# Kernel tuning notes

Hardware: AMD Instinct MI355X
Metric: run time of the kernel (lower is better)

The kernel has to match this reference:

```python
"""One inference step (DEPTH layers) of a hybrid decoder with parallel head groups.

Each layer (shared residual stream, sandwich RMSNorm around every sub-layer):
  h = x + 1/2 * postnorm(SwiGLU_1(prenorm(x)))                 # macaron half-step FFN
  n = prenorm(h);  [b_a | c_a | h_a | u | v] = n @ W_in       # ONE combined input projection
    group A (short gated conv, 8 channel groups x 64):  y_a = b_a * causal_dwconv3(c_a * h_a)
    group B (chunked gMLP spatial gating, 8 heads x 64): y_b = u * (tril(W_s[h]) @ rmsnorm(v) + b_s[h])
                                                          over 128-position chunks
  h = h + postnorm(concat(rmsnorm(y_a), rmsnorm(y_b)) @ W_out)  # ONE output projection
  h = h + 1/2 * postnorm(SwiGLU_2(prenorm(h)))
  h = h + norm(sigmoid(h @ W_pg) * (p[i] @ W_pp))              # per-layer input embedding

Inputs:
  x_prompt (BATCH, SEQ, D_MODEL), x_sample (DEC_BATCH, DEC_SEQ, D_MODEL)
  p_prompt (DEPTH, BATCH, SEQ, PLE_DIM), p_sample (DEPTH, DEC_BATCH, DEC_SEQ, PLE_DIM)
  state_conv (DEPTH, DEC_BATCH, CONV_K-1, CONV_DIM): last 2 conv-input rows (c_a*h_a) of each running sequence
  weights stacked with a leading DEPTH axis.
The chunk mixer needs no state input: PAST_LEN is a multiple of CHUNK, so the sample tokens begin a new chunk.

Output tuple:
  y_prompt           (BATCH, SEQ, D_MODEL)
  y_sample           (DEC_BATCH, DEC_SEQ, D_MODEL)
  new_conv_prompt    (DEPTH, BATCH, CONV_K-1, CONV_DIM)
  new_conv_sample    (DEPTH, DEC_BATCH, CONV_K-1, CONV_DIM)
  chunk_v_prompt     (DEPTH, BATCH, n_cur(SEQ), HEADS_B, HEAD_DIM_B)        normalised v rows of the current chunk
  chunk_v_sample     (DEPTH, DEC_BATCH, n_cur(DEC_SEQ), HEADS_B, HEAD_DIM_B)
  with n_cur(L) = ((L - 1) % CHUNK) + 1.
"""
import jax, jax.numpy as jnp
from jax import lax

D_MODEL = 1024
BATCH = 8
SEQ = 2048
DEPTH = 1
DEC_BATCH = 128
DEC_SEQ = 8

MIX_WIDTH = D_MODEL
CONV_DIM = MIX_WIDTH // 2
CONV_K = 3
HEADS_B = 8
HEAD_DIM_B = (MIX_WIDTH - CONV_DIM) // HEADS_B
CHUNK_DIM = HEADS_B * HEAD_DIM_B
CHUNK = 128
D_FF = ((8 * D_MODEL // 3 + 127) // 128) * 128
PLE_DIM = 256
IN_COLS = 3 * CONV_DIM + 2 * CHUNK_DIM
EPS = 1e-6


def rmsnorm(x, g):
    xf = x.astype(jnp.float32)
    y = xf * lax.rsqrt(jnp.mean(xf * xf, axis=-1, keepdims=True) + EPS)
    return (y * g.astype(jnp.float32)).astype(x.dtype)


def swiglu(x, w_gate, w_up, w_down):
    return (jax.nn.silu(x @ w_gate) * (x @ w_up)) @ w_down


def causal_dwconv(prev, z, w):
    L = z.shape[1]
    full = jnp.concatenate([prev, z], axis=1)
    y = sum(w[k] * full[:, k:k + L] for k in range(CONV_K))
    return y, full[:, full.shape[1] - (CONV_K - 1):]


def chunk_spatial_mix(v, w_s, b_s):
    B, L, H, D = v.shape
    n_chunks = -(-L // CHUNK)
    pad = n_chunks * CHUNK - L
    vp = jnp.pad(v, ((0, 0), (0, pad), (0, 0), (0, 0))).reshape(B, n_chunks, CHUNK, H, D)
    causal = jnp.tril(jnp.ones((CHUNK, CHUNK), dtype=bool))
    wm = jnp.where(causal[None], w_s, jnp.zeros_like(w_s))
    out = jnp.einsum('hts,bcshd->bcthd', wm, vp) + b_s.T[None, None, :, :, None]
    return out.reshape(B, n_chunks * CHUNK, H, D)[:, :L]


def layer(x, p_emb, conv_prev,
          ffn1_pre_g, ffn1_post_g, ffn1_w_gate, ffn1_w_up, ffn1_w_down,
          mix_pre_g, mix_post_g, w_in, conv_w, v_norm_g, w_s, b_s, out_g_a, out_g_b, w_out,
          ffn2_pre_g, ffn2_post_g, ffn2_w_gate, ffn2_w_up, ffn2_w_down,
          ple_w_gate, ple_w_proj, ple_post_g):
    B, L, _ = x.shape
    h = x + 0.5 * rmsnorm(swiglu(rmsnorm(x, ffn1_pre_g), ffn1_w_gate, ffn1_w_up, ffn1_w_down), ffn1_post_g)
    n = rmsnorm(h, mix_pre_g)
    proj = n @ w_in
    o = 0
    b_a = proj[..., o:o + CONV_DIM]; o += CONV_DIM
    c_a = proj[..., o:o + CONV_DIM]; o += CONV_DIM
    h_a = proj[..., o:o + CONV_DIM]; o += CONV_DIM
    u = proj[..., o:o + CHUNK_DIM]; o += CHUNK_DIM
    v = proj[..., o:o + CHUNK_DIM]
    conv_out, new_conv = causal_dwconv(conv_prev, c_a * h_a, conv_w)
    y_a = b_a * conv_out
    v_n = rmsnorm(v.reshape(B, L, HEADS_B, HEAD_DIM_B), v_norm_g)
    mixed = chunk_spatial_mix(v_n, w_s, b_s)
    y_b = (u.reshape(B, L, HEADS_B, HEAD_DIM_B) * mixed).reshape(B, L, CHUNK_DIM)
    n_cur = ((L - 1) % CHUNK) + 1
    v_cur = v_n[:, L - n_cur:]
    y = jnp.concatenate([rmsnorm(y_a, out_g_a), rmsnorm(y_b, out_g_b)], axis=-1) @ w_out
    h = h + rmsnorm(y, mix_post_g)
    h = h + 0.5 * rmsnorm(swiglu(rmsnorm(h, ffn2_pre_g), ffn2_w_gate, ffn2_w_up, ffn2_w_down), ffn2_post_g)
    gate = jax.nn.sigmoid(h @ ple_w_gate)
    h = h + rmsnorm(gate * (p_emb @ ple_w_proj), ple_post_g)
    return h, new_conv, v_cur


def setup_inputs(seed: int = 0) -> dict:
    key = jax.random.key(seed)
    ks = iter(jax.random.split(key, 40))
    f32 = jnp.float32

    def nrm(shape, scale):
        return jax.random.normal(next(ks), shape, f32) * scale

    def gain(shape):
        return 1.0 + 0.05 * jax.random.normal(next(ks), shape, f32)

    d = {}
    d["x_prompt"] = nrm((BATCH, SEQ, D_MODEL), 1.0)
    d["x_sample"] = nrm((DEC_BATCH, DEC_SEQ, D_MODEL), 1.0)
    d["p_prompt"] = nrm((DEPTH, BATCH, SEQ, PLE_DIM), 1.0)
    d["p_sample"] = nrm((DEPTH, DEC_BATCH, DEC_SEQ, PLE_DIM), 1.0)
    d["state_conv"] = nrm((DEPTH, DEC_BATCH, CONV_K - 1, CONV_DIM), 1.0)
    d["ffn1_pre_g"] = gain((DEPTH, D_MODEL))
    d["ffn1_post_g"] = gain((DEPTH, D_MODEL))
    d["ffn1_w_gate"] = nrm((DEPTH, D_MODEL, D_FF), D_MODEL ** -0.5)
    d["ffn1_w_up"] = nrm((DEPTH, D_MODEL, D_FF), D_MODEL ** -0.5)
    d["ffn1_w_down"] = nrm((DEPTH, D_FF, D_MODEL), D_FF ** -0.5)
    d["mix_pre_g"] = gain((DEPTH, D_MODEL))
    d["mix_post_g"] = gain((DEPTH, D_MODEL))
    d["w_in"] = nrm((DEPTH, D_MODEL, IN_COLS), D_MODEL ** -0.5)
    d["conv_w"] = nrm((DEPTH, CONV_K, CONV_DIM), CONV_K ** -0.5)
    d["v_norm_g"] = gain((DEPTH, HEADS_B, HEAD_DIM_B))
    d["w_s"] = nrm((DEPTH, HEADS_B, CHUNK, CHUNK), CHUNK ** -0.5)
    d["b_s"] = 1.0 + nrm((DEPTH, HEADS_B, CHUNK), 0.1)
    d["out_g_a"] = gain((DEPTH, CONV_DIM))
    d["out_g_b"] = gain((DEPTH, CHUNK_DIM))
    d["w_out"] = nrm((DEPTH, MIX_WIDTH, D_MODEL), MIX_WIDTH ** -0.5)
    d["ffn2_pre_g"] = gain((DEPTH, D_MODEL))
    d["ffn2_post_g"] = gain((DEPTH, D_MODEL))
    d["ffn2_w_gate"] = nrm((DEPTH, D_MODEL, D_FF), D_MODEL ** -0.5)
    d["ffn2_w_up"] = nrm((DEPTH, D_MODEL, D_FF), D_MODEL ** -0.5)
    d["ffn2_w_down"] = nrm((DEPTH, D_FF, D_MODEL), D_FF ** -0.5)
    d["ple_w_gate"] = nrm((DEPTH, D_MODEL, D_MODEL), D_MODEL ** -0.5)
    d["ple_w_proj"] = nrm((DEPTH, PLE_DIM, D_MODEL), PLE_DIM ** -0.5)
    d["ple_post_g"] = gain((DEPTH, D_MODEL))
    return d


def reference(x_prompt, x_sample, p_prompt, p_sample, state_conv,
              ffn1_pre_g, ffn1_post_g, ffn1_w_gate, ffn1_w_up, ffn1_w_down,
              mix_pre_g, mix_post_g, w_in, conv_w, v_norm_g, w_s, b_s, out_g_a, out_g_b, w_out,
              ffn2_pre_g, ffn2_post_g, ffn2_w_gate, ffn2_w_up, ffn2_w_down,
              ple_w_gate, ple_w_proj, ple_post_g):
    hp, hs = x_prompt, x_sample
    conv_p_list, conv_s_list, vp_list, vs_list = [], [], [], []
    for i in range(DEPTH):
        w = (ffn1_pre_g[i], ffn1_post_g[i], ffn1_w_gate[i], ffn1_w_up[i], ffn1_w_down[i],
             mix_pre_g[i], mix_post_g[i], w_in[i], conv_w[i], v_norm_g[i], w_s[i], b_s[i],
             out_g_a[i], out_g_b[i], w_out[i],
             ffn2_pre_g[i], ffn2_post_g[i], ffn2_w_gate[i], ffn2_w_up[i], ffn2_w_down[i],
             ple_w_gate[i], ple_w_proj[i], ple_post_g[i])
        zeros_prev = jnp.zeros((hp.shape[0], CONV_K - 1, CONV_DIM), hp.dtype)
        hp, conv_p, v_p = layer(hp, p_prompt[i], zeros_prev, *w)
        hs, conv_s, v_s = layer(hs, p_sample[i], state_conv[i].astype(hs.dtype), *w)
        conv_p_list.append(conv_p)
        conv_s_list.append(conv_s)
        vp_list.append(v_p)
        vs_list.append(v_s)
    new_conv_prompt = jnp.stack(conv_p_list)
    new_conv_sample = jnp.stack(conv_s_list)
    chunk_v_prompt = jnp.stack(vp_list)
    chunk_v_sample = jnp.stack(vs_list)
    return (hp, hs, new_conv_prompt, new_conv_sample, chunk_v_prompt, chunk_v_sample)
```

## Files before the change

kernel.hip:

```cpp
#include <hip/hip_runtime.h>
#include <hip/hip_cooperative_groups.h>
#include <cstdio>
#include <cstdint>
namespace cg = cooperative_groups;
#define MK_DUP 0u
namespace pg8 {
#define PG8_LAS __attribute__((address_space(3)))
typedef unsigned short bf16_t;
typedef short bf16x8 __attribute__((ext_vector_type(8)));
typedef float f32x4 __attribute__((ext_vector_type(4)));
typedef unsigned u32x4 __attribute__((ext_vector_type(4)));
constexpr int BM = 256, BK = 64, HALF = 128, HTB = HALF * BK * 2  , STAGE_BYTES = 8 * HTB, NXCD = 8, WGM = 8;

__host__ __device__ __forceinline__ int lds_byte(int r, int c) { const int st = (r >> 4) * 2 + (c >> 5), rr = r & 15, cc = c & 31, ob = rr * 64 + cc * 2; return st * 1024 + (ob ^ (((ob >> 9) & 1) << 5)); }
__host__ __device__ __forceinline__ void stage_rc(int b, int& R, int& C) { const int st = b / 1024, sb = b % 1024, swz = sb ^ (((sb >> 9) & 1) << 5); R = (st >> 1) * 16 + swz / 64; C = (st & 1) * 32 + (swz % 64) / 2; }
__host__ __device__ __forceinline__ int perm32(int rho) { const int n = rho >> 4, i = rho & 15; return 8 * (i >> 2) + 4 * n + (i & 3); }

struct Unit { int pm, pn, ks; };
struct Gemm { const bf16_t* A; const bf16_t* Bt; int ld, K; };

struct StaticOrder {
    int nM, nN, nwg, G, c;
    __host__ __device__ void init(int M, int N, int G_, int c_) { nM = M / BM; nN = N / BM; nwg = nM * nN; G = G_; c = c_; }
    __host__ __device__ bool next(int i, Unit& u) const {
// ... 7 lines not shown
};
struct SubOrder {
    int pm0, npm, nN, nsl, G, c;
    __host__ __device__ bool next(int i, Unit& u) const {
        const int L = i * G + c; if (c < 0 || L >= npm * nN * nsl) return false;
        const int t = L / nsl; u.ks = L - t * nsl; u.pn = t % nN; u.pm = pm0 + t / nN; return true;
    }
    __device__ __forceinline__ void a_ready(const Unit&) const {}
    __device__ __forceinline__ void done(const Unit&) const {}
};
typedef unsigned u32x2 __attribute__((ext_vector_type(2)));

__device__ __forceinline__ unsigned cvt_pk_bf16(float lo, float hi) { unsigned r; asm("v_cvt_pk_bf16_f32 %0, %1, %2" : "=v"(r) : "v"(lo), "v"(hi)); return r; }
__device__ __forceinline__ float sigmoid_f(float x) { return __builtin_amdgcn_rcpf(1.0f + __builtin_amdgcn_exp2f(x * -1.44269504089f)); }

struct EpiF32 {
    static constexpr bool PERM = false, AFTER_DRAIN = false;
    float* C; int ldc;
    __device__ __forceinline__ void operator()(const f32x4 (&acc)[2][2][4][2], const Unit& u, int wr, int wc, int fr, int fq) const {
        const int row0 = u.pm * BM + wr * 64 + fr, col0 = u.pn * BM + wc * 32 + 4 * fq;
#pragma unroll
        for (int ai = 0; ai < 2; ++ai)
#pragma unroll
            for (int m = 0; m < 4; ++m) { float* rowp = C + (size_t)(row0 + ai * HALF + m * 16) * ldc + col0;
#pragma unroll
                for (int bj = 0; bj < 2; ++bj)
#pragma unroll
                    for (int n = 0; n < 2; ++n) *(f32x4*)(rowp + bj * HALF + n * 16) = acc[ai][bj][m][n]; }
    }
};
struct EpiPle {
    static constexpr bool PERM = false, AFTER_DRAIN = false;
    bf16_t* T; const float* P; int ldc;
    __device__ __forceinline__ void operator()(const f32x4 (&acc)[2][2][4][2], const Unit& u, int wr, int wc, int fr, int fq) const {
        const int row0 = u.pm * BM + wr * 64 + fr, col0 = u.pn * BM + wc * 32 + 4 * fq;
#pragma unroll
        for (int ai = 0; ai < 2; ++ai)
#pragma unroll
            for (int m = 0; m < 4; ++m) { const size_t off = (size_t)(row0 + ai * HALF + m * 16) * ldc + col0;
#pragma unroll
                for (int bj = 0; bj < 2; ++bj)
#pragma unroll
                    for (int n = 0; n < 2; ++n) { const f32x4 p = *(const f32x4*)(P + off + bj * HALF + n * 16); const f32x4 a = acc[ai][bj][m][n];
                        u32x2 w; w.x = cvt_pk_bf16(sigmoid_f(a.x) * p.x, sigmoid_f(a.y) * p.y); w.y = cvt_pk_bf16(sigmoid_f(a.z) * p.z, sigmoid_f(a.w) * p.w);
                        *(u32x2*)(T + off + bj * HALF + n * 16) = w; } }
    }
};
struct EpiF32Slab {
    static constexpr bool PERM = false, AFTER_DRAIN = false;
    float* base0; float* base1; int n0; int pm0;
    __device__ __forceinline__ void operator()(const f32x4 (&acc)[2][2][4][2], const Unit& u, int wr, int wc, int fr, int fq) const {
        const int row0 = (u.pm - pm0) * BM + wr * 64 + fr, col0 = u.pn * BM + wc * 32 + 4 * fq;
        float* C = (u.ks < n0) ? base0 + ((size_t)u.ks << 20) : base1 + ((size_t)(u.ks - n0) << 20);
#pragma unroll
        for (int ai = 0; ai < 2; ++ai)
#pragma unroll
            for (int m = 0; m < 4; ++m) { float* rowp = C + (size_t)(row0 + ai * HALF + m * 16) * 1024 + col0;
#pragma unroll
                for (int bj = 0; bj < 2; ++bj)
#pragma unroll
                    for (int n = 0; n < 2; ++n) *(f32x4*)(rowp + bj * HALF + n * 16) = acc[ai][bj][m][n]; }
    }
};
struct EpiBf16 {
    static constexpr bool PERM = true, AFTER_DRAIN = false;
    bf16_t* O; int ldc; const float* rs;
    __device__ __forceinline__ void operator()(const f32x4 (&acc)[2][2][4][2], const Unit& u, int wr, int wc, int fr, int fq) const {
        const int row0 = u.pm * BM + wr * 64 + fr, col0 = u.pn * BM + wc * 32 + 8 * fq;
#pragma unroll
        for (int ai = 0; ai < 2; ++ai)
#pragma unroll
            for (int m = 0; m < 4; ++m) { const int row = row0 + ai * HALF + m * 16; bf16_t* rowp = O + (size_t)row * ldc + col0; const float r = rs ? rs[row] : 1.0f;
#pragma unroll
                for (int bj = 0; bj < 2; ++bj) { const f32x4 v0 = acc[ai][bj][m][0] * r, v1 = acc[ai][bj][m][1] * r;
                    u32x4 w; w.x = cvt_pk_bf16(v0[0], v0[1]); w.y = cvt_pk_bf16(v0[2], v0[3]); w.z = cvt_pk_bf16(v1[0], v1[1]); w.w = cvt_pk_bf16(v1[2], v1[3]);
                    *(u32x4*)(rowp + bj * HALF) = w; } }
    }
};
struct EpiSwiglu {
    static constexpr bool PERM = true, AFTER_DRAIN = false;
    bf16_t* O; int ldc; const float* rs;
    __device__ __forceinline__ void operator()(const f32x4 (&acc)[2][2][4][2], const Unit& u, int wr, int wc, int fr, int fq) const {
        const int row0 = u.pm * BM + wr * 64 + fr, col0 = u.pn * HALF + wc * 32 + 8 * fq;
#pragma unroll
        for (int ai = 0; ai < 2; ++ai)
#pragma unroll
            for (int m = 0; m < 4; ++m) { const int row = row0 + ai * HALF + m * 16; bf16_t* rowp = O + (size_t)row * ldc + col0; const float r = rs[row];
                const f32x4 g0 = acc[ai][0][m][0] * r, g1 = acc[ai][0][m][1] * r, u0 = acc[ai][1][m][0] * r, u1 = acc[ai][1][m][1] * r;
                f32x4 v0, v1;
#pragma unroll
                for (int j = 0; j < 4; ++j) { v0[j] = g0[j] * sigmoid_f(g0[j]) * u0[j]; v1[j] = g1[j] * sigmoid_f(g1[j]) * u1[j]; }
                u32x4 w; w.x = cvt_pk_bf16(v0[0], v0[1]); w.y = cvt_pk_bf16(v0[2], v0[3]); w.z = cvt_pk_bf16(v1[0], v1[1]); w.w = cvt_pk_bf16(v1[2], v1[3]);
                *(u32x4*)rowp = w; }
    }
};

template <class Epi, class Sched, bool ALIGN_EPI = false, bool SP2 = false>
__device__ __forceinline__ void gemm_phase(PG8_LAS unsigned char* lds, const Gemm g, const Sched& S, const Epi& E) {
    const int tid = threadIdx.x, wid = __builtin_amdgcn_readfirstlane(tid >> 6), lane = tid & 63, wr = wid >> 2, wc = wid & 3, fr = lane & 15, fq = lane >> 4;
    const int K = g.K, nt = K / BK;
    unsigned voffA[2], voffB[2];
#pragma unroll
    for (int i = 0; i < 2; ++i) { int R, C; stage_rc(tid * 16 + i * 8192, R, C); const int Rb = Epi::PERM ? ((R & ~31) + perm32(R & 31)) : R;
        voffA[i] = (unsigned)(R * g.ld + C) * 2u; voffB[i] = (unsigned)(Rb * g.ld + C) * 2u; }
    const size_t kstep = (size_t)(BK * 2);
    const size_t hstepA = (size_t)HALF * g.ld * 2, hstepB = hstepA;
    const size_t kslice = (size_t)K * 2;
    const unsigned ldsw = (unsigned)wid * 1024u;
    const int aoff = lds_byte(wr * 64 + fr, fq * 8), boff = lds_byte(wc * 32 + fr, fq * 8);
#define PG8_SA(b, h) (((b) * 2 + (h)) * HTB)
#define PG8_SB(b, h) ((4 + (b) * 2 + (h)) * HTB)
#define PG8_STAGE(bufoff, gbase, voff) do { _Pragma("unroll") for (int _i = 0; _i < 2; ++_i) \
        __builtin_amdgcn_global_load_lds((const unsigned*)((const char*)(gbase) + (voff)[_i]), (PG8_LAS unsigned*)(lds + (bufoff) + ldsw + _i * 8192), 16, 0, 0); } while (0)
#define PG8_LDA(dst, b, h) do { _Pragma("unroll") for (int m = 0; m < 4; ++m) _Pragma("unroll") for (int k = 0; k < 2; ++k) dst[m][k] = *(const PG8_LAS bf16x8*)(lds + PG8_SA(b, h) + aoff + m * 2048 + k * 1024); } while (0)
// ... 229 lines not shown
        u32x4 o; o.x = cvt_pk_bf16(s[0 * 33], s[1 * 33]); o.y = cvt_pk_bf16(s[2 * 33], s[3 * 33]); o.z = cvt_pk_bf16(s[4 * 33], s[5 * 33]); o.w = cvt_pk_bf16(s[6 * 33], s[7 * 33]);
        *(u32x4*)(WT + (size_t)(drow0 + n) * K + k0 + 8 * c) = o; }
    LDS_WAIT();
}

__device__ __forceinline__ f32x4 bf4(unsigned a, unsigned b) { return (f32x4){bf_lo(a), bf_hi(a), bf_lo(b), bf_hi(b)}; }
template <int MODE>
__device__ __forceinline__ void rp_load_res(int m, const float* __restrict__ resP, const float* __restrict__ resS, const bf16_t* hb, int lane, f32x4 (&h)[4]) {
    if (MODE & 2) { const float* rrow = (m < MP_) ? resP + (size_t)m * DM : resS + (size_t)(m - MP_) * DM;
#pragma unroll
        for (int j = 0; j < 4; ++j) h[j] = ((const f32x4*)rrow)[lane + 64 * j]; }
    else { const u32x2* hr = (const u32x2*)(hb + (size_t)m * DM) + lane;
#pragma unroll
        for (int j = 0; j < 4; ++j) { const u32x2 w = hr[64 * j]; h[j] = bf4(w.x, w.y); } }
}
template <int MODE>
__device__ __forceinline__ void rp_finish(int m, f32x4 (&h)[4], f32x4 (&d)[4], const f32x4 (&gp)[4], float sc, bf16_t* hb, float* __restrict__ rsv, float* __restrict__ outf, int lane) {
    if (MODE & 1) {
        float ss = 0.f;
#pragma unroll
        for (int j = 0; j < 4; ++j) ss += dot4(d[j]);
        const float rs = sc * rsqrtf(wave_sum(ss) * (1.0f / DM) + EPS_);
#pragma unroll
        for (int j = 0; j < 4; ++j) h[j] += d[j] * rs * gp[j];
    }
    if (MODE & 4) {
        float s2 = 0.f;
#pragma unroll
        for (int j = 0; j < 4; ++j) s2 += dot4(h[j]);
        const float rs2 = rsqrtf(wave_sum(s2) * (1.0f / DM) + EPS_);
        if (lane == 0) rsv[m] = rs2;
        u32x2* o = (u32x2*)(hb + (size_t)m * DM) + lane;
#pragma unroll
        for (int j = 0; j < 4; ++j) { const f32x4 v = h[j]; u32x2 w; w.x = cvt_pk_bf16(v.x, v.y); w.y = cvt_pk_bf16(v.z, v.w); o[64 * j] = w; }
    }
    if (MODE & 8) { f32x4* ho = (f32x4*)(outf + (size_t)m * DM) + lane;
#pragma unroll
        for (int j = 0; j < 4; ++j) ho[64 * j] = h[j]; }
}
template <int MODE, int NSL, int N0>
__device__ __forceinline__ void rowpass(const bf16_t* __restrict__ dbuf, const float* slab0, const float* slab1, const float* __restrict__ pp, const float* __restrict__ resP, const float* __restrict__ resS,
                                        bf16_t* hb, float* __restrict__ rsv, float* __restrict__ outf, const float* __restrict__ gpost, float sc, int gw, int NGW, int lane) {
    f32x4 gp[4];
#pragma unroll
    for (int j = 0; j < 4; ++j) gp[j] = (MODE & 1) ? ((const f32x4*)gpost)[lane + 64 * j] : (f32x4){0.f, 0.f, 0.f, 0.f};
    constexpr int NR = 4;
    for (int m0 = gw; m0 < MP_; m0 += NR * NGW) {
        f32x4 hh[NR][4], dd[NR][4]; u32x2 ww[NR][4];
#pragma unroll
        for (int q = 0; q < NR; ++q) { const int m = m0 + q * NGW; if (m < MP_) rp_load_res<MODE>(m, resP, resS, hb, lane, hh[q]); }
        if (MODE & 1) {
#pragma unroll
            for (int q = 0; q < NR; ++q) { const int m = m0 + q * NGW; if (m < MP_) { const u32x2* dr = (const u32x2*)(dbuf + (size_t)m * DM) + lane;
#pragma unroll
                for (int j = 0; j < 4; ++j) ww[q][j] = dr[64 * j]; } }
#pragma unroll
            for (int q = 0; q < NR; ++q)
#pragma unroll
                for (int j = 0; j < 4; ++j) dd[q][j] = bf4(ww[q][j].x, ww[q][j].y);
        }
#pragma unroll
        for (int q = 0; q < NR; ++q) { const int m = m0 + q * NGW; if (m < MP_) rp_finish<MODE>(m, hh[q], dd[q], gp, sc, hb, rsv, outf, lane); }
    }
    if (((gw & 1) == 0)) for (int r = (gw >> 3) * 4 + ((gw & 7) >> 1); r < M_ - MP_; r += (NGW >> 3) * 4) {
        const int m = MP_ + r;
        f32x4 h[4], d[4];
        rp_load_res<MODE>(m, resP, resS, hb, lane, h);
        if (MODE & 1) {
#pragma unroll
            for (int j = 0; j < 4; ++j) { f32x4 t[NSL > 0 ? NSL : 1];
#pragma unroll
                for (int s = 0; s < NSL; ++s) t[s] = ((const f32x4*)(((s < N0) ? slab0 + ((size_t)s << 20) : slab1 + ((size_t)(s - N0) << 20)) + (size_t)r * DM))[lane + 64 * j];
                f32x4 acc = {0.f, 0.f, 0.f, 0.f};
#pragma unroll
                for (int s = 0; s < NSL; ++s) acc += t[s];
                d[j] = acc; }
            if (MODE & 16) { const f32x4* pr = (const f32x4*)(pp + (size_t)m * DM) + lane;
#pragma unroll
                for (int j = 0; j < 4; ++j) { const f32x4 p = pr[64 * j]; d[j].x = pg8::sigmoid_f(d[j].x) * p.x; d[j].y = pg8::sigmoid_f(d[j].y) * p.y; d[j].z = pg8::sigmoid_f(d[j].z) * p.z; d[j].w = pg8::sigmoid_f(d[j].w) * p.w; } }
        }
        rp_finish<MODE>(m, h, d, gp, sc, hb, rsv, outf, lane);
    }
}

__device__ __forceinline__ void mixer_phase(const Args& a, LAS unsigned char* lds, const bf16_t* __restrict__ PROJ, bf16_t* __restrict__ YC, int wave, int lane) {
    constexpr int VP = 1056;
    LAS float* part = (LAS float*)(lds + 128 * VP);
    const int fr = lane & 15, fq = lane >> 4;
    const float* __restrict__ wsm = a.in[15]; const float* __restrict__ bsm = a.in[16];
    float* out = a.out;
    for (int u = blockIdx.x; u < 272; u += gridDim.x) {
        const bool samp = (u >= 256);
        const int R0 = u * 64;
        int s0 = 0, t0 = 0;
        if (!samp) { s0 = (u & 31) * 64; t0 = s0 & 127; }
        const int CB = R0 - t0, kext = t0 + 64;
        const int h = wave; const int nkb = kext >> 5;
        bf16x8 afr[4][4];
#pragma unroll
        for (int kb = 0; kb < 4; ++kb) {
#pragma unroll
            for (int tb = 0; tb < 4; ++tb) {
                f32x4 w0 = {0.f, 0.f, 0.f, 0.f}, w1 = w0; int lim = -1;
                if (kb < nkb) {
                    if (!samp) { const int tt = t0 + tb * 16 + fr, sb = kb * 32 + fq * 8; const float* wp = wsm + (size_t)(h * 128 + tt) * 128 + sb;
                        w0 = *(const f32x4*)wp; w1 = *(const f32x4*)(wp + 4); lim = tt - sb; }
// ... 61 lines not shown
            for (int db = 0; db < 4; ++db) { const u32x2 ur = *(const u32x2*)(up + db * 16); const f32x4 uu = bf4(ur.x, ur.y);
                const f32x4 y = uu * (acc[tb][db] + bias); acc[tb][db] = y; s += dot4(y); }
            s += __shfl_xor(s, 16); s += __shfl_xor(s, 32);
            if (fq == 0) part[h * 64 + t] = s;
        }
        __syncthreads();
#pragma unroll
        for (int tb = 0; tb < 4; ++tb) {
            const int t = tb * 16 + fr; float tot = 0.f;
#pragma unroll
            for (int hh = 0; hh < 8; ++hh) tot += part[hh * 64 + t];
            const float rs = rsqrtf(tot * (1.0f / 512.0f) + EPS_);
            bf16_t* yp = YC + (size_t)(R0 + t) * DM + 512 + h * 64 + fq * 4;
#pragma unroll
            for (int db = 0; db < 4; ++db) { const f32x4 gb = *(const f32x4*)(a.in[18] + h * 64 + db * 16 + fq * 4); const f32x4 y = acc[tb][db] * rs * gb;
                u32x2 w; w.x = cvt_pk_bf16(y.x, y.y); w.y = cvt_pk_bf16(y.z, y.w); *(u32x2*)(yp + db * 16) = w; }
        }
        {
            const int c0 = lane * 8; const float* cw = a.in[13];
            const f32x4 w0a = *(const f32x4*)(cw + c0), w0b = *(const f32x4*)(cw + c0 + 4), w1a = *(const f32x4*)(cw + 512 + c0), w1b = *(const f32x4*)(cw + 512 + c0 + 4),
                        w2a = *(const f32x4*)(cw + 1024 + c0), w2b = *(const f32x4*)(cw + 1024 + c0 + 4);
            const f32x4 gaa = *(const f32x4*)(a.in[17] + c0), gab = *(const f32x4*)(a.in[17] + c0 + 4);
            f32x4 zp2a = {0.f, 0.f, 0.f, 0.f}, zp2b = zp2a, zp1a = zp2a, zp1b = zp2a;
            const int rb = R0 + wave * 8; const int sb_ = (u - 256) * 8 + wave;
            if (samp) { const float* st = a.in[4] + (size_t)sb_ * 1024 + c0; zp2a = *(const f32x4*)st; zp2b = *(const f32x4*)(st + 4); zp1a = *(const f32x4*)(st + 512); zp1b = *(const f32x4*)(st + 516); }
            else if (s0 + wave * 8 > 0) {
                const bf16_t* p2 = PROJ + (size_t)(rb - 2) * NIN + c0; const bf16_t* p1 = p2 + NIN;
                const u32x4 c2 = *(const u32x4*)(p2 + 512), h2 = *(const u32x4*)(p2 + 1024), c1 = *(const u32x4*)(p1 + 512), h1 = *(const u32x4*)(p1 + 1024);
                zp2a = bf4(c2.x, c2.y) * bf4(h2.x, h2.y); zp2b = bf4(c2.z, c2.w) * bf4(h2.z, h2.w); zp1a = bf4(c1.x, c1.y) * bf4(h1.x, h1.y); zp1b = bf4(c1.z, c1.w) * bf4(h1.z, h1.w);
            }
            f32x4 ya[8], yb[8]; float ss[8];
// ... 6 lines not shown
                const f32x4 za = bf4(craw.x, craw.y) * bf4(hraw.x, hraw.y), zb = bf4(craw.z, craw.w) * bf4(hraw.z, hraw.w);
                const f32x4 ca = w0a * zp2a + w1a * zp1a + w2a * za, cb = w0b * zp2b + w1b * zp1b + w2b * zb;
                ya[i] = bf4(braw.x, braw.y) * ca; yb[i] = bf4(braw.z, braw.w) * cb;
                ss[i] = wave_sum(dot4(ya[i]) + dot4(yb[i]));
                if (i >= 6) {
                    if (samp) { float* o = out + OUT_NCS + ((size_t)sb_ * 2 + (i - 6)) * 512 + c0; *(f32x4*)o = za; *(f32x4*)(o + 4) = zb; }
                    else if ((u & 31) == 31 && wave == 7) { float* o = out + OUT_NCP + ((size_t)(u >> 5) * 2 + (i - 6)) * 512 + c0; *(f32x4*)o = za; *(f32x4*)(o + 4) = zb; }
                }
                zp2a = zp1a; zp2b = zp1b; zp1a = za; zp1b = zb;
            }
#pragma unroll
            for (int i = 0; i < 8; ++i) {
                const float rs = rsqrtf(ss[i] * (1.0f / 512.0f) + EPS_);
                const f32x4 y0 = ya[i] * rs * gaa, y1 = yb[i] * rs * gab;
                u32x4 w; w.x = cvt_pk_bf16(y0.x, y0.y); w.y = cvt_pk_bf16(y0.z, y0.w); w.z = cvt_pk_bf16(y1.x, y1.y); w.w = cvt_pk_bf16(y1.z, y1.w);
                *(u32x4*)(YC + (size_t)(rb + i) * DM + c0) = w;
            }
        }
        __syncthreads();
    }
}

__device__ __forceinline__ int fresh_tid() { int t = threadIdx.x; asm volatile("" : "+v"(t)); return t; }
template <bool COOP>
__global__ void __launch_bounds__(512, 2) fwd_kernel(Args a) {
    extern __shared__ __attribute__((aligned(16))) unsigned char lds_raw[];
    LAS unsigned char* lds = (LAS unsigned char*)lds_raw;
    const int tid = threadIdx.x;
    const int G = gridDim.x, NGW = G * 8;
#define LANE_ (fresh_tid() & 63)
#define WAVE_ (__builtin_amdgcn_readfirstlane(fresh_tid() >> 6))
// ... 23 lines not shown
            int r = it; const float* W; int K, N; bf16_t* WT; int mode = 0; const float* gk = nullptr;
            if (r < I_G) { W = a.in[7]; K = DM; N = FF; WT = WGU1; mode = 1; gk = a.in[5]; }
            else if ((r -= I_G) < I_G) { W = a.in[8]; K = DM; N = FF; WT = WGU1; mode = 2; gk = a.in[5]; }
            else if ((r -= I_G) < I_G) { W = a.in[22]; K = DM; N = FF; WT = WGU2; mode = 1; gk = a.in[20]; }
            else if ((r -= I_G) < I_G) { W = a.in[23]; K = DM; N = FF; WT = WGU2; mode = 2; gk = a.in[20]; }
            else if ((r -= I_G) < I_D) { W = a.in[9]; K = FF; N = DM; WT = WD1; }
            else if ((r -= I_D) < I_D) { W = a.in[24]; K = FF; N = DM; WT = WD2; }
            else if ((r -= I_D) < I_IN) { W = a.in[12]; K = DM; N = NIN; WT = WIN; gk = a.in[10]; }
            else if ((r -= I_IN) < I_O) { W = a.in[19]; K = DM; N = DM; WT = WOUT; }
            else if ((r -= I_O) < I_O) { W = a.in[25]; K = DM; N = DM; WT = WPG; }
            else { r -= I_O; W = a.in[26]; K = PLE; N = DM; WT = WPP; }
            const int nblk = N / 32, kb = r / nblk, nb = r % nblk, k0 = 64 * kb, n0 = 32 * nb;
            int drow0 = n0; if (mode) drow0 = (n0 >> 7) * 256 + (n0 & 127) + (mode == 2 ? 128 : 0);
            transpose_item(W, K, N, WT, k0, n0, drow0, scr, lane, gk);
        }
        rowpass<2 | 4, 0, 0>(nullptr, nullptr, nullptr, nullptr, a.in[0], a.in[1], HB, RS, nullptr, nullptr, 0.f, gw, NGW, lane);
    }
    SEAM(0);
    const int bid = (int)blockIdx.x;
#define GEMM_FULL(EPI, Aop, Bop, KK, MM, NN, ...) do { pg8::Gemm g_{Aop, Bop, KK, KK}; pg8::StaticOrder S_; S_.init(MM, NN, G, bid); pg8::EPI E_{__VA_ARGS__}; \
        pg8::gemm_phase<pg8::EPI, pg8::StaticOrder, true, true>(lds, g_, S_, E_); } while (0)
#define GEMM_SPLIT(Aop, Bop, KK, NSL, S0, S1, N0) do { pg8::Gemm g_{Aop, Bop, KK, 256}; pg8::SubOrder S_{64, 4, 4, NSL, G, bid}; pg8::EpiF32Slab E_{S0, S1, N0, 64}; \
        pg8::gemm_phase<pg8::EpiF32Slab, pg8::SubOrder, true, true>(lds, g_, S_, E_); } while (0)
    float* const YCF = (float*)YC;
    if (IN(1)) REP(1) GEMM_FULL(EpiSwiglu, HB, WGU1, DM, M_, NGU, ACT, FF, RS);
    SEAM(1);
    if (IN(2)) REP(2) { GEMM_FULL(EpiBf16, ACT, WD1, FF, MP_, DM, DB, DM, nullptr); GEMM_SPLIT(ACT, WD1, FF, 11, YCF, SLAB2, 8); }
    SEAM(2);
    if (IN(3)) REP(3) rowpass<1 | 2 | 4, 11, 8>(DB, YCF, SLAB2, nullptr, a.in[0], a.in[1], HB, RS, nullptr, a.in[6], 0.5f, GW_, NGW, LANE_);
    SEAM(3);
    if (IN(4)) REP(4) GEMM_FULL(EpiBf16, HB, WIN, DM, M_, NIN, PROJ, NIN, RS);
    SEAM(4);
    if (IN(5)) REP(5) mixer_phase(a, lds, PROJ, YC, WAVE_, LANE_);
    SEAM(5);
#ifdef MK_XBAR
#pragma nounroll
    for (int xb_ = 0; xb_ < MK_XBAR; ++xb_) xcd_barrier(bar);
#endif
    if (IN(6)) REP(6) { GEMM_FULL(EpiBf16, YC, WOUT, DM, MP_, DM, DB, DM, nullptr); GEMM_SPLIT(YC, WOUT, DM, 4, SLAB4, SLAB4, 4); }
    SEAM(6);
    if (IN(7)) rowpass<1 | 4, 4, 4>(DB, SLAB4, SLAB4, nullptr, nullptr, nullptr, HB, RS, nullptr, a.in[11], 1.0f, GW_, NGW, LANE_);
    SEAM(7);
    if (IN(8)) REP(8) GEMM_FULL(EpiSwiglu, HB, WGU2, DM, M_, NGU, ACT, FF, RS);
    SEAM(8);
    if (IN(9)) REP(9) { GEMM_FULL(EpiBf16, ACT, WD2, FF, MP_, DM, DB, DM, nullptr); GEMM_SPLIT(ACT, WD2, FF, 11, YCF, SLAB2, 8); }
    SEAM(9);
    if (IN(10)) {
        rowpass<1 | 4, 11, 8>(DB, YCF, SLAB2, nullptr, nullptr, nullptr, HB, RS, nullptr, a.in[21], 0.5f, GW_, NGW, LANE_);
        const int lane = LANE_, gw = GW_;
        for (int m = gw; m < M_; m += NGW) { const float* pr = (m < MP_) ? a.in[2] + (size_t)m * PLE : a.in[3] + (size_t)(m - MP_) * PLE;
            const f32x4 v = ((const f32x4*)pr)[lane]; u32x2 w; w.x = cvt_pk_bf16(v.x, v.y); w.y = cvt_pk_bf16(v.z, v.w); ((u32x2*)(PB + (size_t)m * PLE))[lane] = w; }
    }
    SEAM(10);
    if (IN(11)) REP(11) { GEMM_FULL(EpiF32, PB, WPP, PLE, MP_, DM, PP, DM);
        { pg8::Gemm g_{PB, WPP, PLE, PLE}; pg8::SubOrder S_{64, 4, 4, 1, G, (bid >= 64 && bid < 80) ? bid - 64 : -1}; pg8::EpiF32 E_{PP, DM};
          pg8::gemm_phase<pg8::EpiF32, pg8::SubOrder, true, true>(lds, g_, S_, E_); } }
    if (IN(12)) REP(12) { GEMM_FULL(EpiPle, HB, WPG, DM, MP_, DM, DB, PP, DM); GEMM_SPLIT(HB, WPG, DM, 4, SLAB4, SLAB4, 4); }
    SEAM(12);
    if (IN(13)) rowpass<1 | 8 | 16, 4, 4>(DB, SLAB4, SLAB4, PP, nullptr, nullptr, HB, nullptr, a.out, a.in[27], 1.0f, GW_, NGW, LANE_);
#undef IN
#undef SEAM
}

// ... 25 lines not shown
```

Measured before the change: 986.5 us.

## Store pre-normalised residual in bf16 buffer and drop row-scale from GEMM epilogues

Rowpasses now write the residual already multiplied by its RMSNorm scale, and the next rowpass undoes it by dividing by the stored scale. This removes the per-row rs multiply and load from the SwiGLU and input-projection epilogues. Global stores in epilogues and the mixer move to raw buffer stores with 32-bit offsets, and SiLU is restructured to share one reciprocal between two lanes. The mixer loop gets a fixed schedule for a 256-block grid. Keeping the residual in normalised bf16 and rescaling it adds rounding error to the residual stream.

```diff
diff --git a/kernel.hip b/kernel.hip
--- a/kernel.hip
+++ b/kernel.hip
@@ -45,25 +45,36 @@
 __device__ __forceinline__ unsigned cvt_pk_bf16(float lo, float hi) { unsigned r; asm("v_cvt_pk_bf16_f32 %0, %1, %2" : "=v"(r) : "v"(lo), "v"(hi)); return r; }
 __device__ __forceinline__ float sigmoid_f(float x) { return __builtin_amdgcn_rcpf(1.0f + __builtin_amdgcn_exp2f(x * -1.44269504089f)); }
 
+#ifndef MK_WT
+#define MK_WT 0
+#endif
+typedef __attribute__((__vector_size__(4 * sizeof(int)))) int rsrc_t;
+constexpr int WT_AUX = MK_WT ? 16 : 0;
+__device__ __forceinline__ auto mk_rsrc(const void* base) { return __builtin_amdgcn_make_buffer_rsrc((void*)base, 0, 0x7fffffff, 0x00020000); }
+#define ST16(rsrc, byteoff, v) __builtin_amdgcn_raw_buffer_store_b128(__builtin_bit_cast(u32x4, v), rsrc, (int)(byteoff), 0, pg8::WT_AUX)
+#define ST8(rsrc, byteoff, v)  __builtin_amdgcn_raw_buffer_store_b64(__builtin_bit_cast(u32x2, v), rsrc, (int)(byteoff), 0, pg8::WT_AUX)
+
 struct EpiF32 {
     static constexpr bool PERM = false, AFTER_DRAIN = false;
     float* C; int ldc;
-    __device__ __forceinline__ void operator()(const f32x4 (&acc)[2][2][4][2], const Unit& u, int wr, int wc, int fr, int fq) const {
-        const int row0 = u.pm * BM + wr * 64 + fr, col0 = u.pn * BM + wc * 32 + 4 * fq;
+    __device__ __forceinline__ void operator()(const f32x4 (&acc)[2][2][4][2], const Unit& u, int wr, int wc, int fr_, int fq_) const {
+        int tl_ = threadIdx.x; asm volatile("" : "+v"(tl_)); const int fr = tl_ & 15, fq = (tl_ >> 4) & 3;
+        const int row0 = u.pm * BM + wr * 64 + fr, col0 = u.pn * BM + wc * 32 + 4 * fq; float* const Cb_ = C;
 #pragma unroll
         for (int ai = 0; ai < 2; ++ai)
 #pragma unroll
-            for (int m = 0; m < 4; ++m) { float* rowp = C + (size_t)(row0 + ai * HALF + m * 16) * ldc + col0;
+            for (int m = 0; m < 4; ++m) { const unsigned ro = ((unsigned)(row0 + ai * HALF + m * 16) * (unsigned)ldc + (unsigned)col0) * 4u;
 #pragma unroll
                 for (int bj = 0; bj < 2; ++bj)
 #pragma unroll
-                    for (int n = 0; n < 2; ++n) *(f32x4*)(rowp + bj * HALF + n * 16) = acc[ai][bj][m][n]; }
+                    for (int n = 0; n < 2; ++n) *(f32x4*)((char*)Cb_ + ro + (bj * HALF + n * 16) * 4) = acc[ai][bj][m][n]; }
     }
 };
 struct EpiPle {
     static constexpr bool PERM = false, AFTER_DRAIN = false;
     bf16_t* T; const float* P; int ldc;
-    __device__ __forceinline__ void operator()(const f32x4 (&acc)[2][2][4][2], const Unit& u, int wr, int wc, int fr, int fq) const {
+    __device__ __forceinline__ void operator()(const f32x4 (&acc)[2][2][4][2], const Unit& u, int wr, int wc, int fr_, int fq_) const {
+        int tl_ = threadIdx.x; asm volatile("" : "+v"(tl_)); const int fr = tl_ & 15, fq = (tl_ >> 4) & 3;
         const int row0 = u.pm * BM + wr * 64 + fr, col0 = u.pn * BM + wc * 32 + 4 * fq;
 #pragma unroll
         for (int ai = 0; ai < 2; ++ai)
@@ -80,55 +91,65 @@
 struct EpiF32Slab {
     static constexpr bool PERM = false, AFTER_DRAIN = false;
     float* base0; float* base1; int n0; int pm0;
-    __device__ __forceinline__ void operator()(const f32x4 (&acc)[2][2][4][2], const Unit& u, int wr, int wc, int fr, int fq) const {
+    __device__ __forceinline__ void operator()(const f32x4 (&acc)[2][2][4][2], const Unit& u, int wr, int wc, int fr_, int fq_) const {
+        int tl_ = threadIdx.x; asm volatile("" : "+v"(tl_)); const int fr = tl_ & 15, fq = (tl_ >> 4) & 3;
         const int row0 = (u.pm - pm0) * BM + wr * 64 + fr, col0 = u.pn * BM + wc * 32 + 4 * fq;
-        float* C = (u.ks < n0) ? base0 + ((size_t)u.ks << 20) : base1 + ((size_t)(u.ks - n0) << 20);
+        float* const Cb_ = (u.ks < n0) ? base0 + ((size_t)u.ks << 20) : base1 + ((size_t)(u.ks - n0) << 20);
 #pragma unroll
         for (int ai = 0; ai < 2; ++ai)
 #pragma unroll
-            for (int m = 0; m < 4; ++m) { float* rowp = C + (size_t)(row0 + ai * HALF + m * 16) * 1024 + col0;
+            for (int m = 0; m < 4; ++m) { const unsigned ro = ((unsigned)(row0 + ai * HALF + m * 16) * 1024u + (unsigned)col0) * 4u;
 #pragma unroll
                 for (int bj = 0; bj < 2; ++bj)
 #pragma unroll
-                    for (int n = 0; n < 2; ++n) *(f32x4*)(rowp + bj * HALF + n * 16) = acc[ai][bj][m][n]; }
+                    for (int n = 0; n < 2; ++n) *(f32x4*)((char*)Cb_ + ro + (bj * HALF + n * 16) * 4) = acc[ai][bj][m][n]; }
     }
 };
 struct EpiBf16 {
     static constexpr bool PERM = true, AFTER_DRAIN = false;
     bf16_t* O; int ldc; const float* rs;
-    __device__ __forceinline__ void operator()(const f32x4 (&acc)[2][2][4][2], const Unit& u, int wr, int wc, int fr, int fq) const {
-        const int row0 = u.pm * BM + wr * 64 + fr, col0 = u.pn * BM + wc * 32 + 8 * fq;
+    __device__ __forceinline__ void operator()(const f32x4 (&acc)[2][2][4][2], const Unit& u, int wr, int wc, int fr_, int fq_) const {
+        int tl_ = threadIdx.x; asm volatile("" : "+v"(tl_)); const int fr = tl_ & 15, fq = (tl_ >> 4) & 3;
+        const int row0 = u.pm * BM + wr * 64 + fr, col0 = u.pn * BM + wc * 32 + 8 * fq; const auto rs_ = mk_rsrc(O);
 #pragma unroll
         for (int ai = 0; ai < 2; ++ai)
 #pragma unroll
-            for (int m = 0; m < 4; ++m) { const int row = row0 + ai * HALF + m * 16; bf16_t* rowp = O + (size_t)row * ldc + col0; const float r = rs ? rs[row] : 1.0f;
+            for (int m = 0; m < 4; ++m) { const int row = row0 + ai * HALF + m * 16; const unsigned ro = ((unsigned)row * (unsigned)ldc + (unsigned)col0) * 2u; const float r = rs ? rs[row] : 1.0f;
 #pragma unroll
                 for (int bj = 0; bj < 2; ++bj) { const f32x4 v0 = acc[ai][bj][m][0] * r, v1 = acc[ai][bj][m][1] * r;
                     u32x4 w; w.x = cvt_pk_bf16(v0[0], v0[1]); w.y = cvt_pk_bf16(v0[2], v0[3]); w.z = cvt_pk_bf16(v1[0], v1[1]); w.w = cvt_pk_bf16(v1[2], v1[3]);
-                    *(u32x4*)(rowp + bj * HALF) = w; } }
+                    ST16(rs_, ro + bj * HALF * 2, w); } }
     }
 };
 struct EpiSwiglu {
     static constexpr bool PERM = true, AFTER_DRAIN = false;
-    bf16_t* O; int ldc; const float* rs;
-    __device__ __forceinline__ void operator()(const f32x4 (&acc)[2][2][4][2], const Unit& u, int wr, int wc, int fr, int fq) const {
-        const int row0 = u.pm * BM + wr * 64 + fr, col0 = u.pn * HALF + wc * 32 + 8 * fq;
+    bf16_t* O; int ldc;
+    static __device__ __forceinline__ f32x4 silu_mul(f32x4 g, f32x4 u) {
+        const f32x4 gc = __builtin_elementwise_max(g, (f32x4){-40.f, -40.f, -40.f, -40.f});
+        const f32x4 t = gc * -1.44269504089f;
+        f32x4 e; e.x = __builtin_amdgcn_exp2f(t.x); e.y = __builtin_amdgcn_exp2f(t.y); e.z = __builtin_amdgcn_exp2f(t.z); e.w = __builtin_amdgcn_exp2f(t.w);
+        const f32x4 d = e + 1.0f;
+        const float r01 = __builtin_amdgcn_rcpf(d.x * d.y), r23 = __builtin_amdgcn_rcpf(d.z * d.w);
+        const f32x4 sg = {d.y * r01, d.x * r01, d.w * r23, d.z * r23};
+        return (gc * sg) * u;
+    }
+    __device__ __forceinline__ void operator()(const f32x4 (&acc)[2][2][4][2], const Unit& u, int wr, int wc, int fr_, int fq_) const {
+        int tl_ = threadIdx.x; asm volatile("" : "+v"(tl_)); const int fr = tl_ & 15, fq = (tl_ >> 4) & 3;
+        const int row0 = u.pm * BM + wr * 64 + fr, col0 = u.pn * HALF + wc * 32 + 8 * fq; const auto rs_ = mk_rsrc(O);
 #pragma unroll
         for (int ai = 0; ai < 2; ++ai)
 #pragma unroll
-            for (int m = 0; m < 4; ++m) { const int row = row0 + ai * HALF + m * 16; bf16_t* rowp = O + (size_t)row * ldc + col0; const float r = rs[row];
-                const f32x4 g0 = acc[ai][0][m][0] * r, g1 = acc[ai][0][m][1] * r, u0 = acc[ai][1][m][0] * r, u1 = acc[ai][1][m][1] * r;
-                f32x4 v0, v1;
-#pragma unroll
-                for (int j = 0; j < 4; ++j) { v0[j] = g0[j] * sigmoid_f(g0[j]) * u0[j]; v1[j] = g1[j] * sigmoid_f(g1[j]) * u1[j]; }
+            for (int m = 0; m < 4; ++m) { const unsigned ro = ((unsigned)(row0 + ai * HALF + m * 16) * (unsigned)ldc + (unsigned)col0) * 2u;
+                const f32x4 v0 = silu_mul(acc[ai][0][m][0], acc[ai][1][m][0]), v1 = silu_mul(acc[ai][0][m][1], acc[ai][1][m][1]);
                 u32x4 w; w.x = cvt_pk_bf16(v0[0], v0[1]); w.y = cvt_pk_bf16(v0[2], v0[3]); w.z = cvt_pk_bf16(v1[0], v1[1]); w.w = cvt_pk_bf16(v1[2], v1[3]);
-                *(u32x4*)rowp = w; }
+                ST16(rs_, ro, w); }
     }
 };
 
 template <class Epi, class Sched, bool ALIGN_EPI = false, bool SP2 = false>
 __device__ __forceinline__ void gemm_phase(PG8_LAS unsigned char* lds, const Gemm g, const Sched& S, const Epi& E) {
-    const int tid = threadIdx.x, wid = __builtin_amdgcn_readfirstlane(tid >> 6), lane = tid & 63, wr = wid >> 2, wc = wid & 3, fr = lane & 15, fq = lane >> 4;
+    int tid_ = threadIdx.x; asm volatile("" : "+v"(tid_));
+    const int tid = tid_, wid = __builtin_amdgcn_readfirstlane(tid >> 6), lane = tid & 63, wr = wid >> 2, wc = wid & 3, fr = lane & 15, fq = lane >> 4;
     const int K = g.K, nt = K / BK;
     unsigned voffA[2], voffB[2];
 #pragma unroll
@@ -388,8 +409,12 @@
 #pragma unroll
         for (int j = 0; j < 4; ++j) { const u32x2 w = hr[64 * j]; h[j] = bf4(w.x, w.y); } }
 }
+__device__ __forceinline__ int vzero() { int z; asm volatile("v_mov_b32 %0, 0" : "=v"(z)); return z; }
 template <int MODE>
-__device__ __forceinline__ void rp_finish(int m, f32x4 (&h)[4], f32x4 (&d)[4], const f32x4 (&gp)[4], float sc, bf16_t* hb, float* __restrict__ rsv, float* __restrict__ outf, int lane) {
+__device__ __forceinline__ void rp_finish(int m, f32x4 (&h)[4], f32x4 (&d)[4], const f32x4 (&gp)[4], float sc, bf16_t* hb, float* rsv, float* __restrict__ outf, int lane, float hin_scale) {
+    if (MODE & 32) {
+#pragma unroll
+        for (int j = 0; j < 4; ++j) h[j] *= hin_scale; }
     if (MODE & 1) {
         float ss = 0.f;
 #pragma unroll
@@ -404,9 +429,10 @@
         for (int j = 0; j < 4; ++j) s2 += dot4(h[j]);
         const float rs2 = rsqrtf(wave_sum(s2) * (1.0f / DM) + EPS_);
         if (lane == 0) rsv[m] = rs2;
-        u32x2* o = (u32x2*)(hb + (size_t)m * DM) + lane;
-#pragma unroll
-        for (int j = 0; j < 4; ++j) { const f32x4 v = h[j]; u32x2 w; w.x = cvt_pk_bf16(v.x, v.y); w.y = cvt_pk_bf16(v.z, v.w); o[64 * j] = w; }
+        const float osc = (MODE & 64) ? rs2 : 1.0f;
+        const auto hrs = pg8::mk_rsrc(hb); const unsigned ho = (unsigned)m * (DM * 2u) + (unsigned)lane * 8u;
+#pragma unroll
+        for (int j = 0; j < 4; ++j) { const f32x4 v = h[j] * osc; u32x2 w; w.x = cvt_pk_bf16(v.x, v.y); w.y = cvt_pk_bf16(v.z, v.w); ST8(hrs, ho + 512u * j, w); }
     }
     if (MODE & 8) { f32x4* ho = (f32x4*)(outf + (size_t)m * DM) + lane;
 #pragma unroll
@@ -414,15 +440,15 @@
 }
 template <int MODE, int NSL, int N0>
 __device__ __forceinline__ void rowpass(const bf16_t* __restrict__ dbuf, const float* slab0, const float* slab1, const float* __restrict__ pp, const float* __restrict__ resP, const float* __restrict__ resS,
-                                        bf16_t* hb, float* __restrict__ rsv, float* __restrict__ outf, const float* __restrict__ gpost, float sc, int gw, int NGW, int lane) {
-    f32x4 gp[4];
+                                        bf16_t* hb, float* rsv, float* __restrict__ outf, const float* __restrict__ gpost, float sc, int gw, int NGW, int lane) {
+    f32x4 gp[4]; const int vz = vzero();
 #pragma unroll
     for (int j = 0; j < 4; ++j) gp[j] = (MODE & 1) ? ((const f32x4*)gpost)[lane + 64 * j] : (f32x4){0.f, 0.f, 0.f, 0.f};
     constexpr int NR = 4;
     for (int m0 = gw; m0 < MP_; m0 += NR * NGW) {
-        f32x4 hh[NR][4], dd[NR][4]; u32x2 ww[NR][4];
-#pragma unroll
-        for (int q = 0; q < NR; ++q) { const int m = m0 + q * NGW; if (m < MP_) rp_load_res<MODE>(m, resP, resS, hb, lane, hh[q]); }
+        f32x4 hh[NR][4], dd[NR][4]; u32x2 ww[NR][4]; float isc[NR];
+#pragma unroll
+        for (int q = 0; q < NR; ++q) { const int m = m0 + q * NGW; isc[q] = 1.0f; if (m < MP_) { rp_load_res<MODE>(m, resP, resS, hb, lane, hh[q]); if (MODE & 32) isc[q] = rsv[m + vz]; } }
         if (MODE & 1) {
 #pragma unroll
             for (int q = 0; q < NR; ++q) { const int m = m0 + q * NGW; if (m < MP_) { const u32x2* dr = (const u32x2*)(dbuf + (size_t)m * DM) + lane;
@@ -434,12 +460,13 @@
                 for (int j = 0; j < 4; ++j) dd[q][j] = bf4(ww[q][j].x, ww[q][j].y);
         }
 #pragma unroll
-        for (int q = 0; q < NR; ++q) { const int m = m0 + q * NGW; if (m < MP_) rp_finish<MODE>(m, hh[q], dd[q], gp, sc, hb, rsv, outf, lane); }
+        for (int q = 0; q < NR; ++q) { const int m = m0 + q * NGW; if (m < MP_) rp_finish<MODE>(m, hh[q], dd[q], gp, sc, hb, rsv, outf, lane, (MODE & 32) ? 1.0f / isc[q] : 1.0f); }
     }
     if (((gw & 1) == 0)) for (int r = (gw >> 3) * 4 + ((gw & 7) >> 1); r < M_ - MP_; r += (NGW >> 3) * 4) {
         const int m = MP_ + r;
-        f32x4 h[4], d[4];
+        f32x4 h[4], d[4]; float isc1 = 1.0f;
         rp_load_res<MODE>(m, resP, resS, hb, lane, h);
+        if (MODE & 32) isc1 = rsv[m + vz];
         if (MODE & 1) {
 #pragma unroll
             for (int j = 0; j < 4; ++j) { f32x4 t[NSL > 0 ? NSL : 1];
@@ -453,17 +480,22 @@
 #pragma unroll
                 for (int j = 0; j < 4; ++j) { const f32x4 p = pr[64 * j]; d[j].x = pg8::sigmoid_f(d[j].x) * p.x; d[j].y = pg8::sigmoid_f(d[j].y) * p.y; d[j].z = pg8::sigmoid_f(d[j].z) * p.z; d[j].w = pg8::sigmoid_f(d[j].w) * p.w; } }
         }
-        rp_finish<MODE>(m, h, d, gp, sc, hb, rsv, outf, lane);
+        rp_finish<MODE>(m, h, d, gp, sc, hb, rsv, outf, lane, (MODE & 32) ? 1.0f / isc1 : 1.0f);
     }
 }
 
 __device__ __forceinline__ void mixer_phase(const Args& a, LAS unsigned char* lds, const bf16_t* __restrict__ PROJ, bf16_t* __restrict__ YC, int wave, int lane) {
     constexpr int VP = 1056;
+    const auto ycrs = pg8::mk_rsrc(YC);
     LAS float* part = (LAS float*)(lds + 128 * VP);
     const int fr = lane & 15, fq = lane >> 4;
     const float* __restrict__ wsm = a.in[15]; const float* __restrict__ bsm = a.in[16];
     float* out = a.out;
-    for (int u = blockIdx.x; u < 272; u += gridDim.x) {
+    const int G_ = (int)gridDim.x, b_ = (int)blockIdx.x;
+    for (int it = 0;; ++it) {
+        int u;
+        if (G_ == 256) { if (it == 0) u = b_; else if (it == 1 && (b_ & 1) == 0 && b_ < 32) u = 256 + (b_ >> 1); else break; }
+        else { u = b_ + it * G_; if (u >= 272) break; }
         const bool samp = (u >= 256);
         const int R0 = u * 64;
         int s0 = 0, t0 = 0;
@@ -555,7 +587,7 @@
             bf16_t* yp = YC + (size_t)(R0 + t) * DM + 512 + h * 64 + fq * 4;
 #pragma unroll
             for (int db = 0; db < 4; ++db) { const f32x4 gb = *(const f32x4*)(a.in[18] + h * 64 + db * 16 + fq * 4); const f32x4 y = acc[tb][db] * rs * gb;
-                u32x2 w; w.x = cvt_pk_bf16(y.x, y.y); w.y = cvt_pk_bf16(y.z, y.w); *(u32x2*)(yp + db * 16) = w; }
+                u32x2 w; w.x = cvt_pk_bf16(y.x, y.y); w.y = cvt_pk_bf16(y.z, y.w); ST8(ycrs, (unsigned)((R0 + t) * DM + 512 + h * 64 + fq * 4 + db * 16) * 2u, w); }
         }
         {
             const int c0 = lane * 8; const float* cw = a.in[13];
@@ -592,7 +624,7 @@
                 const float rs = rsqrtf(ss[i] * (1.0f / 512.0f) + EPS_);
                 const f32x4 y0 = ya[i] * rs * gaa, y1 = yb[i] * rs * gab;
                 u32x4 w; w.x = cvt_pk_bf16(y0.x, y0.y); w.y = cvt_pk_bf16(y0.z, y0.w); w.z = cvt_pk_bf16(y1.x, y1.y); w.w = cvt_pk_bf16(y1.z, y1.w);
-                *(u32x4*)(YC + (size_t)(rb + i) * DM + c0) = w;
+                ST16(ycrs, (unsigned)((rb + i) * DM + c0) * 2u, w);
             }
         }
         __syncthreads();
@@ -646,7 +678,7 @@
             int drow0 = n0; if (mode) drow0 = (n0 >> 7) * 256 + (n0 & 127) + (mode == 2 ? 128 : 0);
             transpose_item(W, K, N, WT, k0, n0, drow0, scr, lane, gk);
         }
-        rowpass<2 | 4, 0, 0>(nullptr, nullptr, nullptr, nullptr, a.in[0], a.in[1], HB, RS, nullptr, nullptr, 0.f, gw, NGW, lane);
+        rowpass<2 | 4 | 64, 0, 0>(nullptr, nullptr, nullptr, nullptr, a.in[0], a.in[1], HB, RS, nullptr, nullptr, 0.f, gw, NGW, lane);
     }
     SEAM(0);
     const int bid = (int)blockIdx.x;
@@ -655,13 +687,13 @@
 #define GEMM_SPLIT(Aop, Bop, KK, NSL, S0, S1, N0) do { pg8::Gemm g_{Aop, Bop, KK, 256}; pg8::SubOrder S_{64, 4, 4, NSL, G, bid}; pg8::EpiF32Slab E_{S0, S1, N0, 64}; \
         pg8::gemm_phase<pg8::EpiF32Slab, pg8::SubOrder, true, true>(lds, g_, S_, E_); } while (0)
     float* const YCF = (float*)YC;
-    if (IN(1)) REP(1) GEMM_FULL(EpiSwiglu, HB, WGU1, DM, M_, NGU, ACT, FF, RS);
+    if (IN(1)) REP(1) GEMM_FULL(EpiSwiglu, HB, WGU1, DM, M_, NGU, ACT, FF);
     SEAM(1);
     if (IN(2)) REP(2) { GEMM_FULL(EpiBf16, ACT, WD1, FF, MP_, DM, DB, DM, nullptr); GEMM_SPLIT(ACT, WD1, FF, 11, YCF, SLAB2, 8); }
     SEAM(2);
-    if (IN(3)) REP(3) rowpass<1 | 2 | 4, 11, 8>(DB, YCF, SLAB2, nullptr, a.in[0], a.in[1], HB, RS, nullptr, a.in[6], 0.5f, GW_, NGW, LANE_);
+    if (IN(3)) rowpass<1 | 4 | 32 | 64, 11, 8>(DB, YCF, SLAB2, nullptr, nullptr, nullptr, HB, RS, nullptr, a.in[6], 0.5f, GW_, NGW, LANE_);
     SEAM(3);
-    if (IN(4)) REP(4) GEMM_FULL(EpiBf16, HB, WIN, DM, M_, NIN, PROJ, NIN, RS);
+    if (IN(4)) REP(4) GEMM_FULL(EpiBf16, HB, WIN, DM, M_, NIN, PROJ, NIN, nullptr);
     SEAM(4);
     if (IN(5)) REP(5) mixer_phase(a, lds, PROJ, YC, WAVE_, LANE_);
     SEAM(5);
@@ -671,14 +703,14 @@
 #endif
     if (IN(6)) REP(6) { GEMM_FULL(EpiBf16, YC, WOUT, DM, MP_, DM, DB, DM, nullptr); GEMM_SPLIT(YC, WOUT, DM, 4, SLAB4, SLAB4, 4); }
     SEAM(6);
-    if (IN(7)) rowpass<1 | 4, 4, 4>(DB, SLAB4, SLAB4, nullptr, nullptr, nullptr, HB, RS, nullptr, a.in[11], 1.0f, GW_, NGW, LANE_);
+    if (IN(7)) rowpass<1 | 4 | 32 | 64, 4, 4>(DB, SLAB4, SLAB4, nullptr, nullptr, nullptr, HB, RS, nullptr, a.in[11], 1.0f, GW_, NGW, LANE_);
     SEAM(7);
-    if (IN(8)) REP(8) GEMM_FULL(EpiSwiglu, HB, WGU2, DM, M_, NGU, ACT, FF, RS);
+    if (IN(8)) REP(8) GEMM_FULL(EpiSwiglu, HB, WGU2, DM, M_, NGU, ACT, FF);
     SEAM(8);
     if (IN(9)) REP(9) { GEMM_FULL(EpiBf16, ACT, WD2, FF, MP_, DM, DB, DM, nullptr); GEMM_SPLIT(ACT, WD2, FF, 11, YCF, SLAB2, 8); }
     SEAM(9);
     if (IN(10)) {
-        rowpass<1 | 4, 11, 8>(DB, YCF, SLAB2, nullptr, nullptr, nullptr, HB, RS, nullptr, a.in[21], 0.5f, GW_, NGW, LANE_);
+        rowpass<1 | 4 | 32, 11, 8>(DB, YCF, SLAB2, nullptr, nullptr, nullptr, HB, RS, nullptr, a.in[21], 0.5f, GW_, NGW, LANE_);
         const int lane = LANE_, gw = GW_;
         for (int m = gw; m < M_; m += NGW) { const float* pr = (m < MP_) ? a.in[2] + (size_t)m * PLE : a.in[3] + (size_t)(m - MP_) * PLE;
             const f32x4 v = ((const f32x4*)pr)[lane]; u32x2 w; w.x = cvt_pk_bf16(v.x, v.y); w.y = cvt_pk_bf16(v.z, v.w); ((u32x2*)(PB + (size_t)m * PLE))[lane] = w; }
```

After: 956.5 us. 1.03x faster.
